# Kernel tuning notes

Measured on AMD Instinct MI355X. Metric: run time of the kernel, lower is better.

The kernel has to match this reference:

```python
"""One inference step of a 1-layer hybrid chunk-causal streaming encoder (Hymba-style parallel head groups).

Each layer is a single pre-RMSNorm mixer sub-layer. One combined input projection feeds two head groups:
  A) sliding-window GQA (16 q heads, 4 kv heads, head_dim 64) with QK-norm, NoPE and learned per-head
     attention sinks. The window of 128 frames is rounded to whole chunks: a frame in chunk c reads chunks c-2, c-1, c.
  B) GLA linear attention (4 heads, key dim 128, value dim 256) with a low-rank sigmoid forget gate
     (rank 16, temperature 16) and a per-token causal recurrence, evaluated in chunks of 64.
Each branch output is multiplied by its own SiLU gate path, the two are concatenated, and one output
projection is added to the residual stream.

Inputs:
  x_prompt  (BATCH, SEQ, D_MODEL)          first SEQ frames of BATCH new streams
  x_sample  (DEC_BATCH, DEC_SEQ, D_MODEL)  next frames of DEC_BATCH running streams (positions PAST_LEN..)
  cache_k, cache_v (DEPTH, DEC_BATCH, ATT_CACHE, N_KV, HEAD_DIM)  rolling window of the last
                   min(WINDOW, PAST_LEN) post-QK-norm keys / values
  state_gla (DEPTH, DEC_BATCH, N_GLA, GLA_DK, GLA_DV)  GLA recurrent state after PAST_LEN frames
  weights (leading DEPTH axis).

Returns the tuple:
  (y_prompt      (BATCH, SEQ, D_MODEL),
   y_sample      (DEC_BATCH, DEC_SEQ, D_MODEL),
   win_k_prompt  (DEPTH, BATCH, ATT_CACHE, N_KV, HEAD_DIM),
   win_v_prompt  (DEPTH, BATCH, ATT_CACHE, N_KV, HEAD_DIM),
   gla_prompt    (DEPTH, BATCH, N_GLA, GLA_DK, GLA_DV),
   win_k_sample  (DEPTH, DEC_BATCH, ATT_CACHE, N_KV, HEAD_DIM),
   win_v_sample  (DEPTH, DEC_BATCH, ATT_CACHE, N_KV, HEAD_DIM),
   gla_sample    (DEPTH, DEC_BATCH, N_GLA, GLA_DK, GLA_DV))
"""
import jax, jax.numpy as jnp
from jax import lax
import numpy as np

D_MODEL = 2048
BATCH = 8
SEQ = 4096
DEPTH = 1
DEC_BATCH = 16
DEC_SEQ = 16
PAST_LEN = 4096

CHUNK = 64
WINDOW = 128
WIN_CHUNKS = WINDOW // CHUNK
ATT_WIDTH = D_MODEL // 2
GLA_WIDTH = D_MODEL - ATT_WIDTH
HEAD_DIM = 64
N_HEADS = ATT_WIDTH // HEAD_DIM
N_KV = 4
GQA_REP = N_HEADS // N_KV
N_GLA = 4
GLA_DV = GLA_WIDTH // N_GLA
GLA_DK = GLA_DV // 2
GLA_KW = N_GLA * GLA_DK
GATE_RANK = 16
GATE_TAU = 16.0
EPS = 1e-6
ATT_SCALE = HEAD_DIM ** -0.5
ATT_CACHE = min(WINDOW, PAST_LEN)
IN_SIZES = (ATT_WIDTH, N_KV * HEAD_DIM, N_KV * HEAD_DIM, ATT_WIDTH,
            GLA_KW, GLA_KW, GLA_WIDTH, GLA_WIDTH, GATE_RANK)
IN_TOTAL = sum(IN_SIZES)
SPLITS = tuple(int(s) for s in np.cumsum(IN_SIZES)[:-1])


def rmsnorm(x, g):
    xf = x.astype(jnp.float32)
    y = xf * lax.rsqrt(jnp.mean(xf * xf, axis=-1, keepdims=True) + EPS)
    return (y * g.astype(jnp.float32)).astype(x.dtype)


def sink_softmax(s, sink):
    m = jnp.maximum(jnp.max(s, axis=-1, keepdims=True), sink)
    e = jnp.exp(s - m)
    return e / (jnp.sum(e, axis=-1, keepdims=True) + jnp.exp(sink - m))


def branch_inputs(x, norm_g, w_in, w_gate_up, b_gate, q_norm_g, k_norm_g):
    B, T, _ = x.shape
    xn = rmsnorm(x, norm_g)
    h = xn @ w_in
    qa, ka, va, ga, qg, kg, vg, gg, lr = jnp.split(h, SPLITS, axis=-1)
    qa = rmsnorm(qa.reshape(B, T, N_HEADS, HEAD_DIM), q_norm_g)
    ka = rmsnorm(ka.reshape(B, T, N_KV, HEAD_DIM), k_norm_g)
    va = va.reshape(B, T, N_KV, HEAD_DIM)
    qg = qg.reshape(B, T, N_GLA, GLA_DK) * (GLA_DK ** -0.5)
    kg = kg.reshape(B, T, N_GLA, GLA_DK)
    vg = vg.reshape(B, T, N_GLA, GLA_DV)
    log_a = jax.nn.log_sigmoid((lr @ w_gate_up + b_gate).astype(jnp.float32)) / GATE_TAU
    log_a = log_a.reshape(B, T, N_GLA, GLA_DK)
    return qa, ka, va, ga, qg, kg, vg, gg, log_a


def swa_prompt(q, k, v, sinks):
    B, S = q.shape[:2]
    n = S // CHUNK
    L = (WIN_CHUNKS + 1) * CHUNK
    qb = q.reshape(B, n, CHUNK, N_KV, GQA_REP, HEAD_DIM).astype(jnp.float32)
    pad = ((0, 0), (WINDOW, 0), (0, 0), (0, 0))
    kp = jnp.pad(k, pad).reshape(B, n + WIN_CHUNKS, CHUNK, N_KV, HEAD_DIM)
    vp = jnp.pad(v, pad).reshape(B, n + WIN_CHUNKS, CHUNK, N_KV, HEAD_DIM)
    kband = jnp.concatenate([kp[:, i:i + n] for i in range(WIN_CHUNKS + 1)], axis=2)
    vband = jnp.concatenate([vp[:, i:i + n] for i in range(WIN_CHUNKS + 1)], axis=2)
    key_pos = jnp.arange(n)[:, None] * CHUNK - WINDOW + jnp.arange(L)[None, :]
    valid = key_pos >= 0
    s = jnp.einsum('bnqgrd,bnkgd->bngrqk', qb, kband.astype(jnp.float32)) * ATT_SCALE
    s = jnp.where(valid[None, :, None, None, None, :], s, -jnp.inf)
    sink = sinks.astype(jnp.float32).reshape(N_KV, GQA_REP)[None, None, :, :, None, None]
    p = sink_softmax(s, sink)
    o = jnp.einsum('bngrqk,bnkgd->bnqgrd', p.astype(v.dtype), vband)
    return o.reshape(B, S, ATT_WIDTH)


def swa_sample(q, k_new, v_new, cache_k, cache_v, sinks):
    B, T = q.shape[:2]
    keys = jnp.concatenate([cache_k.astype(k_new.dtype), k_new], axis=1)
    vals = jnp.concatenate([cache_v.astype(v_new.dtype), v_new], axis=1)
    qg = q.reshape(B, T, N_KV, GQA_REP, HEAD_DIM).astype(jnp.float32)
    s = jnp.einsum('btgrd,bsgd->bgrts', qg, keys.astype(jnp.float32)) * ATT_SCALE
    sink = sinks.astype(jnp.float32).reshape(N_KV, GQA_REP)[None, :, :, None, None]
    p = sink_softmax(s, sink)
    o = jnp.einsum('bgrts,bsgd->btgrd', p.astype(vals.dtype), vals).reshape(B, T, ATT_WIDTH)
    return o, keys[:, -ATT_CACHE:], vals[:, -ATT_CACHE:]


def gla_scan(q, k, v, log_a, s0):
    B, T, H, _ = q.shape
    blk = min(CHUNK, T)
    n = T // blk

    def blocks(a):
        return jnp.moveaxis(a.astype(jnp.float32).reshape(B, n, blk, H, a.shape[-1]), 1, 0)

    causal = jnp.tril(jnp.ones((blk, blk), dtype=bool))

    def step(S, inp):
        qc, kc, vc, ac = inp
        bcum = jnp.cumsum(ac, axis=1)
        diff = bcum[:, :, None] - bcum[:, None, :]
        decay = jnp.exp(jnp.where(causal[None, :, :, None, None], diff, -jnp.inf))
        att = jnp.einsum('bijhd,bjhd->bhij', qc[:, :, None] * decay, kc)
        o = (jnp.einsum('bhij,bjhe->bihe', att, vc)
             + jnp.einsum('bihd,bhde->bihe', qc * jnp.exp(bcum), S))
        blast = bcum[:, -1]
        S = (jnp.exp(blast)[..., None] * S
             + jnp.einsum('bjhd,bjhe->bhde', kc * jnp.exp(blast[:, None] - bcum), vc))
        return S, o

    S, o = lax.scan(step, s0.astype(jnp.float32), (blocks(q), blocks(k), blocks(v), blocks(log_a)))
    o = jnp.moveaxis(o, 0, 1).reshape(B, T, H, v.shape[-1])
    return o, S


def merge(x, o_attn, ga, o_gla, gg, gla_norm_g, w_out):
    B, T, _ = x.shape
    o_gla = rmsnorm(o_gla.astype(x.dtype), gla_norm_g).reshape(B, T, GLA_WIDTH)
    mix = jnp.concatenate([o_attn * jax.nn.silu(ga), o_gla * jax.nn.silu(gg)], axis=-1)
    return x + mix @ w_out


def setup_inputs(seed: int = 0) -> dict:
    key = jax.random.key(seed)
    ks = jax.random.split(key, 16)
    f32 = jnp.float32
    nrm = jax.random.normal
    return {
        "x_prompt": nrm(ks[0], (BATCH, SEQ, D_MODEL), f32),
        "x_sample": nrm(ks[1], (DEC_BATCH, DEC_SEQ, D_MODEL), f32),
        "cache_k": nrm(ks[2], (DEPTH, DEC_BATCH, ATT_CACHE, N_KV, HEAD_DIM), f32),
        "cache_v": nrm(ks[3], (DEPTH, DEC_BATCH, ATT_CACHE, N_KV, HEAD_DIM), f32),
        "state_gla": nrm(ks[4], (DEPTH, DEC_BATCH, N_GLA, GLA_DK, GLA_DV), f32) * 0.5,
        "norm_g": 1.0 + 0.02 * nrm(ks[5], (DEPTH, D_MODEL), f32),
        "w_in": nrm(ks[6], (DEPTH, D_MODEL, IN_TOTAL), f32) * D_MODEL ** -0.5,
        "w_gate_up": nrm(ks[7], (DEPTH, GATE_RANK, GLA_KW), f32) * GATE_RANK ** -0.5,
        "b_gate": 0.1 * nrm(ks[8], (DEPTH, GLA_KW), f32),
        "q_norm_g": 1.0 + 0.02 * nrm(ks[9], (DEPTH, HEAD_DIM), f32),
        "k_norm_g": 1.0 + 0.02 * nrm(ks[10], (DEPTH, HEAD_DIM), f32),
        "sinks": 0.5 * nrm(ks[11], (DEPTH, N_HEADS), f32),
        "gla_norm_g": 1.0 + 0.02 * nrm(ks[12], (DEPTH, GLA_DV), f32),
        "w_out": nrm(ks[13], (DEPTH, ATT_WIDTH + GLA_WIDTH, D_MODEL), f32) * (ATT_WIDTH + GLA_WIDTH) ** -0.5,
    }


def reference(x_prompt, x_sample, cache_k, cache_v, state_gla, norm_g, w_in, w_gate_up, b_gate,
              q_norm_g, k_norm_g, sinks, gla_norm_g, w_out):
    h_p, h_s = x_prompt, x_sample
    pk, pv, ps, sk, sv, ss = [], [], [], [], [], []
    for l in range(DEPTH):
        qa, ka, va, ga, qg, kg, vg, gg, la = branch_inputs(
            h_p, norm_g[l], w_in[l], w_gate_up[l], b_gate[l], q_norm_g[l], k_norm_g[l])
        oa = swa_prompt(qa, ka, va, sinks[l])
        s0 = jnp.zeros((h_p.shape[0], N_GLA, GLA_DK, GLA_DV), jnp.float32)
        og, sg = gla_scan(qg, kg, vg, la, s0)
        h_p = merge(h_p, oa, ga, og, gg, gla_norm_g[l], w_out[l])
        pk.append(ka[:, -ATT_CACHE:])
        pv.append(va[:, -ATT_CACHE:])
        ps.append(sg.astype(state_gla.dtype))
        qa, ka, va, ga, qg, kg, vg, gg, la = branch_inputs(
            h_s, norm_g[l], w_in[l], w_gate_up[l], b_gate[l], q_norm_g[l], k_norm_g[l])
        oa, nk, nv = swa_sample(qa, ka, va, cache_k[l], cache_v[l], sinks[l])
        og, sg = gla_scan(qg, kg, vg, la, state_gla[l])
        h_s = merge(h_s, oa, ga, og, gg, gla_norm_g[l], w_out[l])
        sk.append(nk)
        sv.append(nv)
        ss.append(sg.astype(state_gla.dtype))
    return (h_p, h_s, jnp.stack(pk), jnp.stack(pv), jnp.stack(ps), jnp.stack(sk), jnp.stack(sv), jnp.stack(ss))
```

## Files before the change

kernel.hip:

```cpp
#include <hip/hip_runtime.h>
#include <hip/hip_cooperative_groups.h>
#include <cstdio>
#include <cstdint>
namespace cg = cooperative_groups;
namespace pg8 {
#define PG8_LAS __attribute__((address_space(3)))
typedef unsigned short bf16_t;
typedef short bf16x8 __attribute__((ext_vector_type(8)));
typedef float f32x4 __attribute__((ext_vector_type(4)));
typedef unsigned u32x4 __attribute__((ext_vector_type(4)));
constexpr int BM = 256, BK = 64, HALF = 128, HTB = HALF * BK * 2  , STAGE_BYTES = 8 * HTB, NXCD = 8, WGM = 8;

__host__ __device__ __forceinline__ int lds_byte(int r, int c) { const int st = (r >> 4) * 2 + (c >> 5), rr = r & 15, cc = c & 31, ob = rr * 64 + cc * 2; return st * 1024 + (ob ^ (((ob >> 9) & 1) << 5)); }
__host__ __device__ __forceinline__ void stage_rc(int b, int& R, int& C) { const int st = b / 1024, sb = b % 1024, swz = sb ^ (((sb >> 9) & 1) << 5); R = (st >> 1) * 16 + swz / 64; C = (st & 1) * 32 + (swz % 64) / 2; }
__host__ __device__ __forceinline__ int perm32(int rho) { const int n = rho >> 4, i = rho & 15; return 8 * (i >> 2) + 4 * n + (i & 3); }

struct Unit { int pm, pn; };
struct Gemm { const bf16_t* A; const bf16_t* Bt; int M, N, K; };

struct StaticOrder {
    int nM, nN, nwg, G, c;
    __host__ __device__ void init(int M, int N, int G_, int c_) { nM = M / BM; nN = N / BM; nwg = nM * nN; G = G_; c = c_; }
    __host__ __device__ bool next(int i, Unit& u) const {
        const long L = (long)i * G + c; if (L >= nwg) return false;
        int wgid = (int)L; { const int q = nwg / NXCD, r = nwg % NXCD, xcd = wgid % NXCD, off = wgid / NXCD; wgid = (xcd < r ? xcd * (q + 1) : r * (q + 1) + (xcd - r) * q) + off; }
        const int nig = WGM * nN, gid = wgid / nig, fm = gid * WGM, gsz = (nM - fm) < WGM ? (nM - fm) : WGM;
        u.pm = fm + ((wgid % nig) % gsz); u.pn = (wgid % nig) / gsz; return true;
    }
    __device__ __forceinline__ void a_ready(const Unit&) const {}
    __device__ __forceinline__ void done(const Unit&) const {}
};

__device__ __forceinline__ unsigned cvt_pk_bf16(float lo, float hi) { unsigned r; asm volatile("v_cvt_pk_bf16_f32 %0, %1, %2" : "=v"(r) : "v"(lo), "v"(hi)); return r; }
struct EpiH {
    static constexpr bool PERM = true, AFTER_DRAIN = false;
    bf16_t* O; int ldc;
    __device__ __forceinline__ void operator()(const f32x4 (&acc)[2][2][4][2], const Unit& u, int wr, int wc, int fr, int fq) const {
        const int row0 = u.pm * BM + wr * 64 + fr, col0 = u.pn * BM + wc * 32 + 8 * fq;
#pragma unroll
        for (int ai = 0; ai < 2; ++ai)
#pragma unroll
            for (int m = 0; m < 4; ++m) { bf16_t* rowp = O + (size_t)(row0 + ai * HALF + m * 16) * ldc + col0;
#pragma unroll
                for (int bj = 0; bj < 2; ++bj) { const f32x4 v0 = acc[ai][bj][m][0], v1 = acc[ai][bj][m][1];
                    u32x4 w; w.x = cvt_pk_bf16(v0[0], v0[1]); w.y = cvt_pk_bf16(v0[2], v0[3]); w.z = cvt_pk_bf16(v1[0], v1[1]); w.w = cvt_pk_bf16(v1[2], v1[3]);
                    *(u32x4*)(rowp + bj * HALF) = w; } }
    }
};
struct EpiRes {
    static constexpr bool PERM = false, AFTER_DRAIN = false;
    const float* xa; const float* xb; float* C; int split_pm;
    __device__ __forceinline__ void operator()(const f32x4 (&acc)[2][2][4][2], const Unit& u, int wr, int wc, int fr, int fq) const {
        const int lrow0 = wr * 64 + fr, col0 = u.pn * BM + wc * 32 + 4 * fq;
        const float* xt = (u.pm < split_pm) ? xa + (size_t)u.pm * BM * 2048 : xb + (size_t)(u.pm - split_pm) * BM * 2048;
        float* ct = C + (size_t)u.pm * BM * 2048;
#pragma unroll
        for (int ai = 0; ai < 2; ++ai)
#pragma unroll
            for (int m = 0; m < 4; ++m) { const size_t off = (size_t)(lrow0 + ai * HALF + m * 16) * 2048 + col0;
#pragma unroll
                for (int bj = 0; bj < 2; ++bj)
#pragma unroll
                    for (int n = 0; n < 2; ++n) *(f32x4*)(ct + off + bj * HALF + n * 16) = acc[ai][bj][m][n] + *(const f32x4*)(xt + off + bj * HALF + n * 16); }
    }
};
template <class Epi, class Sched, bool ALIGN_EPI = false, bool SP2 = false>
__device__ __forceinline__ void gemm_phase(PG8_LAS unsigned char* lds, const Gemm g, const Sched& S, const Epi& E) {
    int tid_ = threadIdx.x; asm volatile("" : "+v"(tid_));
    const int tid = tid_, wid = __builtin_amdgcn_readfirstlane(tid >> 6), lane = tid & 63, wr = wid >> 2, wc = wid & 3, fr = lane & 15, fq = lane >> 4;
    const int K = g.K, nt = K / BK;
    unsigned voffA[2], voffB[2];
#pragma unroll
    for (int i = 0; i < 2; ++i) { int R, C; stage_rc(tid * 16 + i * 8192, R, C); const int Rb = Epi::PERM ? ((R & ~31) + perm32(R & 31)) : R;
        voffA[i] = (unsigned)(R * K + C) * 2u; voffB[i] = (unsigned)(Rb * K + C) * 2u; }
    const size_t kstep = (size_t)(BK * 2);
    const size_t hstep = (size_t)HALF * K * 2;
    const size_t tstep = 2 * hstep;
    const unsigned ldsw = (unsigned)wid * 1024u;
    const int aoff = lds_byte(wr * 64 + fr, fq * 8), boff = lds_byte(wc * 32 + fr, fq * 8);
#define PG8_SA(b, h) (((b) * 2 + (h)) * HTB)
#define PG8_SB(b, h) ((4 + (b) * 2 + (h)) * HTB)
#define PG8_STAGE(bufoff, gbase, voff) do { _Pragma("unroll") for (int _i = 0; _i < 2; ++_i) \
        __builtin_amdgcn_global_load_lds((const unsigned*)((const char*)(gbase) + (voff)[_i]), (PG8_LAS unsigned*)(lds + (bufoff) + ldsw + _i * 8192), 16, 0, 0); } while (0)
#define PG8_LDA(dst, b, h) do { _Pragma("unroll") for (int m = 0; m < 4; ++m) _Pragma("unroll") for (int k = 0; k < 2; ++k) dst[m][k] = *(const PG8_LAS bf16x8*)(lds + PG8_SA(b, h) + aoff + m * 2048 + k * 1024); } while (0)
#define PG8_LDB(dst, b, h) do { _Pragma("unroll") for (int n = 0; n < 2; ++n) _Pragma("unroll") for (int k = 0; k < 2; ++k) dst[n][k] = *(const PG8_LAS bf16x8*)(lds + PG8_SB(b, h) + boff + n * 2048 + k * 1024); } while (0)
#define PG8_MMA(ai, bj, At, Bt) do { __builtin_amdgcn_s_setprio(1); _Pragma("unroll") for (int m = 0; m < 4; ++m) _Pragma("unroll") for (int n = 0; n < 2; ++n) _Pragma("unroll") for (int k = 0; k < 2; ++k) \
        acc[ai][bj][m][n] = __builtin_amdgcn_mfma_f32_16x16x32_bf16(Bt[n][k], At[m][k], acc[ai][bj][m][n], 0, 0, 0); __builtin_amdgcn_s_setprio(0); } while (0)
#define PG8_WAIT_V(n) asm volatile("s_waitcnt vmcnt(" #n ")" ::: "memory")
#define PG8_WAIT_L(n) asm volatile("s_waitcnt lgkmcnt(" #n ")" ::: "memory")
#define PG8_BAR __builtin_amdgcn_s_barrier()
#define PG8_SCHED __builtin_amdgcn_sched_barrier(0)
    Unit cur, nxt; int ui = 0;
    if (!S.next(0, cur)) return;
    f32x4 acc[2][2][4][2];
#pragma unroll
    for (int a = 0; a < 2; ++a)
#pragma unroll
        for (int b = 0; b < 2; ++b)
#pragma unroll
            for (int m = 0; m < 4; ++m)
#pragma unroll
                for (int n = 0; n < 2; ++n) acc[a][b][m][n] = (f32x4){0.f, 0.f, 0.f, 0.f};
    bf16x8 At[4][2], B0[2][2], B1[2][2];
    const char* cA = (const char*)g.A + (size_t)cur.pm * tstep; const char* cB = (const char*)g.Bt + (size_t)cur.pn * tstep;
    S.a_ready(cur);
    if constexpr (SP2) {
        PG8_STAGE(PG8_SB(0, 0), cB, voffB); PG8_STAGE(PG8_SB(0, 1), cB + hstep, voffB); PG8_STAGE(PG8_SA(0, 0), cA, voffA); PG8_STAGE(PG8_SA(0, 1), cA + hstep, voffA);
        if (wr == 1) PG8_BAR;
        PG8_WAIT_V(2); PG8_BAR;
        PG8_STAGE(PG8_SB(1, 0), cB + kstep, voffB); PG8_STAGE(PG8_SA(1, 0), cA + kstep, voffA); PG8_STAGE(PG8_SB(1, 1), cB + hstep + kstep, voffB);
        PG8_WAIT_V(6); PG8_BAR;
    } else {
        PG8_STAGE(PG8_SB(0, 0), cB, voffB); PG8_STAGE(PG8_SA(0, 0), cA, voffA); PG8_STAGE(PG8_SB(0, 1), cB + hstep, voffB); PG8_STAGE(PG8_SA(0, 1), cA + hstep, voffA);
        if (wr == 1) PG8_BAR;
        PG8_WAIT_V(4); PG8_BAR;
        PG8_STAGE(PG8_SB(1, 0), cB + kstep, voffB); PG8_STAGE(PG8_SA(1, 0), cA + kstep, voffA); PG8_STAGE(PG8_SB(1, 1), cB + hstep + kstep, voffB);
        PG8_WAIT_V(6); PG8_BAR;
    }
    for (;;) {
        const bool has_next = S.next(ui + 1, nxt);
        const char* nA = has_next ? (const char*)g.A + (size_t)nxt.pm * tstep : cA; const char* nB = has_next ? (const char*)g.Bt + (size_t)nxt.pn * tstep : cB;
        for (int t = 0; t < nt; t += 2) {
            const bool last = (t == nt - 2);
            const char* a1 = cA + (size_t)(t + 1) * kstep;
            const char* a2 = last ? nA : cA + (size_t)(t + 2) * kstep; const char* b2 = last ? nB : cB + (size_t)(t + 2) * kstep;
            const char* a3 = a2 + kstep; const char* b3 = b2 + kstep;
            if (last && has_next) S.a_ready(nxt);
            if constexpr (SP2) {
            PG8_LDB(B0, 0, 0); PG8_LDB(B1, 0, 1); PG8_SCHED; PG8_LDA(At, 0, 0); PG8_STAGE(PG8_SA(1, 1), a1 + hstep, voffA);
            PG8_WAIT_V(8); PG8_WAIT_L(0); PG8_BAR; PG8_MMA(0, 0, At, B0); PG8_MMA(0, 1, At, B1); PG8_BAR; PG8_SCHED;
            PG8_LDA(At, 0, 1); PG8_STAGE(PG8_SB(0, 0), b2, voffB); PG8_STAGE(PG8_SB(0, 1), b2 + hstep, voffB); PG8_STAGE(PG8_SA(0, 0), a2, voffA);
            PG8_WAIT_V(8); PG8_WAIT_L(0); PG8_BAR; PG8_MMA(1, 0, At, B0); PG8_MMA(1, 1, At, B1); PG8_BAR; PG8_SCHED;
            PG8_LDB(B0, 1, 0); PG8_LDB(B1, 1, 1); PG8_SCHED; PG8_LDA(At, 1, 0); PG8_STAGE(PG8_SA(0, 1), a2 + hstep, voffA);
            PG8_WAIT_V(8); PG8_WAIT_L(0); PG8_BAR; PG8_MMA(0, 0, At, B0); PG8_MMA(0, 1, At, B1); PG8_BAR; PG8_SCHED;
            PG8_LDA(At, 1, 1); PG8_STAGE(PG8_SB(1, 0), b3, voffB); PG8_STAGE(PG8_SB(1, 1), b3 + hstep, voffB); PG8_STAGE(PG8_SA(1, 0), a3, voffA);
            PG8_WAIT_V(8); PG8_WAIT_L(0); PG8_BAR; PG8_MMA(1, 0, At, B0); PG8_MMA(1, 1, At, B1); PG8_BAR; PG8_SCHED;
            } else {
            PG8_LDB(B0, 0, 0); PG8_SCHED; PG8_LDA(At, 0, 0); PG8_STAGE(PG8_SA(1, 1), a1 + hstep, voffA);
            PG8_WAIT_L(8); PG8_BAR; PG8_WAIT_L(0); PG8_MMA(0, 0, At, B0); PG8_BAR; PG8_SCHED;
            PG8_LDB(B1, 0, 1); PG8_STAGE(PG8_SB(0, 0), b2, voffB);
            PG8_BAR; PG8_WAIT_L(0); PG8_MMA(0, 1, At, B1); PG8_BAR;
            PG8_LDA(At, 0, 1); PG8_STAGE(PG8_SA(0, 0), a2, voffA);
            PG8_BAR; PG8_WAIT_L(0); PG8_MMA(1, 0, At, B0); PG8_BAR; PG8_SCHED;
            PG8_STAGE(PG8_SB(0, 1), b2 + hstep, voffB);
            PG8_WAIT_V(6); PG8_BAR; PG8_MMA(1, 1, At, B1); PG8_BAR;
            PG8_LDB(B0, 1, 0); PG8_SCHED; PG8_LDA(At, 1, 0); PG8_STAGE(PG8_SA(0, 1), a2 + hstep, voffA);
            PG8_WAIT_L(8); PG8_BAR; PG8_WAIT_L(0); PG8_MMA(0, 0, At, B0); PG8_BAR; PG8_SCHED;
            PG8_LDB(B1, 1, 1); PG8_STAGE(PG8_SB(1, 0), b3, voffB);
            PG8_BAR; PG8_WAIT_L(0); PG8_MMA(0, 1, At, B1); PG8_BAR;
            PG8_LDA(At, 1, 1); PG8_STAGE(PG8_SA(1, 0), a3, voffA);
            PG8_BAR; PG8_WAIT_L(0); PG8_MMA(1, 0, At, B0); PG8_BAR; PG8_SCHED;
            PG8_STAGE(PG8_SB(1, 1), b3 + hstep, voffB);
            PG8_WAIT_V(6); PG8_BAR; PG8_MMA(1, 1, At, B1); PG8_BAR;
            }
        }
        if constexpr (ALIGN_EPI) { if (wr == 0) PG8_BAR; }
        if constexpr (!Epi::AFTER_DRAIN) { E(acc, cur, wr, wc, fr, fq); S.done(cur); }
        if (!has_next) break;
#pragma unroll
        for (int a = 0; a < 2; ++a)
#pragma unroll
            for (int b = 0; b < 2; ++b)
#pragma unroll
                for (int m = 0; m < 4; ++m)
#pragma unroll
                    for (int n = 0; n < 2; ++n) acc[a][b][m][n] = (f32x4){0.f, 0.f, 0.f, 0.f};
        cur = nxt; cA = nA; cB = nB; ++ui;
        if constexpr (ALIGN_EPI) { if (wr == 1) PG8_BAR; }
    }
    PG8_WAIT_V(0);
    if constexpr (!ALIGN_EPI) { if (wr == 0) PG8_BAR; }
    PG8_BAR;
    if constexpr (Epi::AFTER_DRAIN) { E.fused(acc, cur, wr, wc, fr, fq, lds, wid, lane); S.done(cur); }
#undef PG8_SA
#undef PG8_SB
#undef PG8_STAGE
#undef PG8_LDA
#undef PG8_LDB
#undef PG8_MMA
#undef PG8_WAIT_V
#undef PG8_WAIT_L
#undef PG8_BAR
#undef PG8_SCHED
}
}
#define LAS __attribute__((address_space(3)))
#define DI __device__ __forceinline__
typedef unsigned short bf16;
typedef short bf16x8 __attribute__((ext_vector_type(8)));
typedef float f32x4 __attribute__((ext_vector_type(4)));
typedef float f32x16 __attribute__((ext_vector_type(16)));
typedef unsigned u32x4 __attribute__((ext_vector_type(4)));
typedef unsigned u32x2 __attribute__((ext_vector_type(2)));
typedef float f32x2_t __attribute__((ext_vector_type(2)));
typedef __bf16 bf16x2_t __attribute__((ext_vector_type(2)));

constexpr int DM = 2048, NB = 8, SEQL = 4096, DECB = 16, DECS = 16;
constexpr int MP = NB * SEQL, MS = DECB * DECS, MT = MP + MS;
constexpr int NIN = 5648, LDH = 5888;
constexpr int C_QA = 0, C_KA = 1024, C_VA = 1280, C_GA = 1536, C_QG = 2560, C_KG = 3072, C_VG = 3584, C_GG = 4608, C_LR = 5632;
constexpr float EPS = 1e-6f;
constexpr size_t MiB = 1u << 20;
constexpr size_t WS_WG = 0, WS_WO = 24 * MiB, WS_XB = 32 * MiB, WS_MIX = 161 * MiB, WS_H = 290 * MiB, WS_L = 662 * MiB, WS_D = 694 * MiB, WS_KT = 695 * MiB, WS_DV = 728 * MiB, WS_END = 730 * MiB;
static_assert(WS_H + (size_t)MT * LDH * 2 <= WS_L && (size_t)LDH * DM * 2 <= WS_WO && WS_XB + (size_t)MT * DM * 2 <= WS_MIX && WS_MIX + (size_t)MT * DM * 2 <= WS_H, "ws map");
constexpr size_t O_YP = 0, O_YS = (size_t)MP * DM, O_WKP = O_YS + (size_t)MS * DM, O_WVP = O_WKP + 262144, O_GP = O_WVP + 262144,
                 O_WKS = O_GP + 1048576, O_WVS = O_WKS + 524288, O_GS = O_WVS + 524288, O_END = O_GS + 2097152;
constexpr int LDS_BYTES = 155648;
constexpr int NTHREADS = 512;

struct Params {
    const float *x_p, *x_s, *cache_k, *cache_v, *state, *norm_g, *w_in, *w_gu, *b_gate, *qng, *kng, *sinks, *gng, *w_out;
    float* out; unsigned char* ws;
};

DI unsigned pk2(float lo, float hi) { f32x2_t v = {lo, hi}; bf16x2_t b = __builtin_convertvector(v, bf16x2_t); return __builtin_bit_cast(unsigned, b); }
DI float bflo(unsigned u) { return __uint_as_float(u << 16); }
DI float bfhi(unsigned u) { return __uint_as_float(u & 0xffff0000u); }
DI float wave_sum(float v) {
#pragma unroll
    for (int o = 1; o < 64; o <<= 1) v += __shfl_xor(v, o);
    return v;
}
DI float silu(float x) { return x / (1.f + __expf(-x)); }
#define BAR_LDS() do { asm volatile("s_waitcnt lgkmcnt(0)" ::: "memory"); __builtin_amdgcn_s_barrier(); asm volatile("" ::: "memory"); } while (0)
#define MFMA32(a, b, c) __builtin_amdgcn_mfma_f32_32x32x16_bf16((a), (b), (c), 0, 0, 0)
DI f32x16 zero16() { f32x16 z;
#pragma unroll
    for (int i = 0; i < 16; ++i) z[i] = 0.f;
    return z; }
template <int S> DI bf16x8 pack_step(const f32x16& x) {
    u32x4 p; p.x = pk2(x[8 * S + 0], x[8 * S + 1]); p.y = pk2(x[8 * S + 2], x[8 * S + 3]); p.z = pk2(x[8 * S + 4], x[8 * S + 5]); p.w = pk2(x[8 * S + 6], x[8 * S + 7]);
    return __builtin_bit_cast(bf16x8, p);
}
DI bf16x8 lds_b128(LAS const unsigned char* p) { return *(LAS const bf16x8*)p; }
DI bf16x8 lds_2xb64(LAS const unsigned char* p0, LAS const unsigned char* p1) {
    const u32x2 a = *(LAS const u32x2*)p0, b = *(LAS const u32x2*)p1; u32x4 r; r.x = a.x; r.y = a.y; r.z = b.x; r.w = b.y; return __builtin_bit_cast(bf16x8, r);
}

DI void p0_transpose_item(const float* W, const float* rs, int K, int N, bf16* WT, LAS float* scr, int item, int lane) {
    const int nblk = (N + 31) / 32, kb = item / nblk, nb = item % nblk, k0 = 64 * kb, n0 = 32 * nb;
#pragma unroll 8
    for (int i = 0; i < 32; ++i) { const int kk = 2 * i + (lane >> 5), n = n0 + (lane & 31);
        float v = (n < N) ? W[(size_t)(k0 + kk) * N + n] : 0.f; if (rs) v *= rs[k0 + kk];
        scr[kk * 33 + (lane & 31)] = v; }
    asm volatile("s_waitcnt lgkmcnt(0)" ::: "memory");
    const int c = lane & 7;
#pragma unroll
    for (int j = 0; j < 4; ++j) { const int n = (lane >> 3) + 8 * j; LAS const float* s = scr + (8 * c) * 33 + n;
        u32x4 o; o.x = pk2(s[0 * 33], s[1 * 33]); o.y = pk2(s[2 * 33], s[3 * 33]); o.z = pk2(s[4 * 33], s[5 * 33]); o.w = pk2(s[6 * 33], s[7 * 33]);
        *(u32x4*)(WT + (size_t)(n0 + n) * K + k0 + 8 * c) = o; }
    asm volatile("s_waitcnt lgkmcnt(0)" ::: "memory");
}
DI void p0_prologue(const Params& P, LAS unsigned char* lds, int tid) {
    const int lane = tid & 63, wave = tid >> 6, G = gridDim.x;
    const int gw = blockIdx.x * 8 + wave, NGW = G * 8;
    LAS float* scr = (LAS float*)(lds + wave * 16384);
    bf16* WG = (bf16*)(P.ws + WS_WG); bf16* WO = (bf16*)(P.ws + WS_WO); bf16* XB = (bf16*)(P.ws + WS_XB);
    constexpr int I_IN = (DM / 64) * ((NIN + 31) / 32), I_OUT = (DM / 64) * (DM / 32);
    for (int it = gw; it < I_IN + I_OUT; it += NGW) {
        if (it < I_IN) p0_transpose_item(P.w_in, P.norm_g, DM, NIN, WG, scr, it, lane);
        else p0_transpose_item(P.w_out, nullptr, DM, DM, WO, scr, it - I_IN, lane);
    }
    { const size_t n16 = (size_t)(LDH - 5664) * DM * 2 / 16; u32x4* z = (u32x4*)(WG + (size_t)5664 * DM);
      for (size_t i = (size_t)blockIdx.x * NTHREADS + tid; i < n16; i += (size_t)G * NTHREADS) z[i] = (u32x4){0u, 0u, 0u, 0u}; }
    for (int r = gw; r < MT; r += NGW) {
        const float* src = (r < MP) ? P.x_p + (size_t)r * DM : P.x_s + (size_t)(r - MP) * DM;
        const f32x4* xr = (const f32x4*)src + lane;
        f32x4 v[8]; float s = 0.f;
#pragma unroll
        for (int j = 0; j < 8; ++j) { v[j] = xr[64 * j]; s += (v[j].x * v[j].x + v[j].y * v[j].y) + (v[j].z * v[j].z + v[j].w * v[j].w); }
        const float rstd = rsqrtf(wave_sum(s) * (1.f / DM) + EPS);
        u32x2* o8 = (u32x2*)(XB + (size_t)r * DM) + lane;
#pragma unroll
        for (int j = 0; j < 8; ++j) { u32x2 w; w.x = pk2(v[j].x * rstd, v[j].y * rstd); w.y = pk2(v[j].z * rstd, v[j].w * rstd); o8[64 * j] = w; }
    }
}
DI void load8_h(const bf16* p, float (&v)[8]) { const u32x4 r = *(const u32x4*)p; v[0] = bflo(r.x); v[1] = bfhi(r.x); v[2] = bflo(r.y); v[3] = bfhi(r.y); v[4] = bflo(r.z); v[5] = bfhi(r.z); v[6] = bflo(r.w); v[7] = bfhi(r.w); }
DI void load8_f(const float* p, float (&v)[8]) { const f32x4 a = *(const f32x4*)p, b = *(const f32x4*)(p + 4); v[0] = a.x; v[1] = a.y; v[2] = a.z; v[3] = a.w; v[4] = b.x; v[5] = b.y; v[6] = b.z; v[7] = b.w; }
DI void store8_f(float* p, const float (&v)[8]) { *(f32x4*)p = (f32x4){v[0], v[1], v[2], v[3]}; *(f32x4*)(p + 4) = (f32x4){v[4], v[5], v[6], v[7]}; }
DI void norm8(float (&v)[8], const float* g, int part, float extra) {
    float ss = 0.f;
#pragma unroll
    for (int i = 0; i < 8; ++i) ss += v[i] * v[i];
    ss += __shfl_xor(ss, 1); ss += __shfl_xor(ss, 2); ss += __shfl_xor(ss, 4);
    const float rs = rsqrtf(ss * (1.f / 64.f) + EPS) * extra;
    const f32x4 g0 = *(const f32x4*)(g + part * 8), g1 = *(const f32x4*)(g + part * 8 + 4);
    v[0] *= rs * g0.x; v[1] *= rs * g0.y; v[2] *= rs * g0.z; v[3] *= rs * g0.w; v[4] *= rs * g1.x; v[5] *= rs * g1.y; v[6] *= rs * g1.z; v[7] *= rs * g1.w;
}
DI void win_items(const Params& P, int tid) {
    const bf16* H = (const bf16*)(P.ws + WS_H);
    const int ngrp = 4096 + 8192;
    for (int gt = blockIdx.x * NTHREADS + tid; gt < ((ngrp * 8 + 63) & ~63); gt += gridDim.x * NTHREADS) {
        int grp = gt >> 3; const int part = gt & 7; const bool act = grp < ngrp; if (!act) grp = 0;
        float kv[8], vv[8]; float* ok; float* ov; bool do_norm = true;
        if (grp < 4096) { const int b = grp >> 9, j = (grp >> 2) & 127, g = grp & 3; const size_t hrow = (size_t)b * SEQL + (SEQL - 128) + j;
            load8_h(H + hrow * LDH + C_KA + g * 64 + part * 8, kv); load8_h(H + hrow * LDH + C_VA + g * 64 + part * 8, vv);
            const size_t o = ((size_t)(b * 128 + j) * 4 + g) * 64 + part * 8; ok = P.out + O_WKP + o; ov = P.out + O_WVP + o; }
        else { const int s = grp - 4096, b = s >> 9, j = (s >> 2) & 127, g = s & 3;
            const size_t o = ((size_t)(b * 128 + j) * 4 + g) * 64 + part * 8; ok = P.out + O_WKS + o; ov = P.out + O_WVS + o;
            if (j < 112) { const size_t ci = ((size_t)(b * 128 + j + 16) * 4 + g) * 64 + part * 8; load8_f(P.cache_k + ci, kv); load8_f(P.cache_v + ci, vv); do_norm = false; }
            else { const size_t hrow = (size_t)MP + b * DECS + (j - 112);
                load8_h(H + hrow * LDH + C_KA + g * 64 + part * 8, kv); load8_h(H + hrow * LDH + C_VA + g * 64 + part * 8, vv); } }
        float kn[8];
#pragma unroll
        for (int i = 0; i < 8; ++i) kn[i] = kv[i];
        norm8(kn, P.kng, part, 1.f);
        if (do_norm) {
#pragma unroll
            for (int i = 0; i < 8; ++i) kv[i] = kn[i]; }
        if (act) { store8_f(ok, kv); store8_f(ov, vv); }
    }
}

constexpr int AK_STRIDE = 144, AV_STRIDE = 400, AO_STRIDE = 144;
constexpr int A_K_OFF = 0, A_V_OFF = 192 * AK_STRIDE  , A_O_OFF = A_V_OFF + 64 * AV_STRIDE  , A_END = A_O_OFF + 8 * 32 * AO_STRIDE  ;
static_assert(A_END <= LDS_BYTES, "attention LDS");
DI void att_unit(const Params& P, LAS unsigned char* lds, int tid, int u) {
    asm volatile("" : "+v"(tid));
    const bf16* H = (const bf16*)(P.ws + WS_H); bf16* MIX = (bf16*)(P.ws + WS_MIX);
    const int lane = tid & 63, w = tid >> 6, r32 = lane & 31, hh = lane >> 5;
    const bool sample = u >= 2048;
    int b, c, g; if (!sample) { b = u >> 8; c = (u >> 2) & 63; g = u & 3; } else { const int v = u - 2048; b = v >> 2; c = 0; g = v & 3; }
    const int j_lo = sample ? 0 : ((c >= 2) ? 0 : (2 - c) * 64), j_hi = sample ? 144 : 192;
    const size_t krow0 = sample ? (size_t)MP + b * DECS - 128 : (size_t)b * SEQL + (size_t)(c - 2) * 64;
#pragma unroll
    for (int i = 0; i < 3; ++i) { const int p = tid + NTHREADS * i, key = p >> 3, part = p & 7;
        const bool valid = key >= j_lo && key < j_hi, cached = sample && key < 128;
        float kv[8];
#pragma unroll
        for (int e = 0; e < 8; ++e) kv[e] = 0.f;
        if (valid) { if (cached) load8_f(P.cache_k + ((size_t)(b * 128 + key) * 4 + g) * 64 + part * 8, kv); else load8_h(H + (krow0 + key) * LDH + C_KA + g * 64 + part * 8, kv); }
        float kn[8];
#pragma unroll
        for (int e = 0; e < 8; ++e) kn[e] = kv[e];
        norm8(kn, P.kng, part, 1.f);
        if (!cached) {
#pragma unroll
            for (int e = 0; e < 8; ++e) kv[e] = kn[e]; }
        u32x4 o; o.x = pk2(kv[0], kv[1]); o.y = pk2(kv[2], kv[3]); o.z = pk2(kv[4], kv[5]); o.w = pk2(kv[6], kv[7]);
        *(LAS u32x4*)(lds + A_K_OFF + key * AK_STRIDE + part * 16) = o; }
#pragma unroll
    for (int it = 0; it < 2; ++it) { const int q = tid + NTHREADS * it;
        if (q < 768) { const int kp = q % 96, part = q / 96; float v0[8], v1[8];
#pragma unroll
            for (int e = 0; e < 8; ++e) { v0[e] = 0.f; v1[e] = 0.f; }
            const int k0 = 2 * kp, k1 = 2 * kp + 1;
            if (k0 >= j_lo && k0 < j_hi) { if (sample && k0 < 128) load8_f(P.cache_v + ((size_t)(b * 128 + k0) * 4 + g) * 64 + part * 8, v0); else load8_h(H + (krow0 + k0) * LDH + C_VA + g * 64 + part * 8, v0); }
            if (k1 >= j_lo && k1 < j_hi) { if (sample && k1 < 128) load8_f(P.cache_v + ((size_t)(b * 128 + k1) * 4 + g) * 64 + part * 8, v1); else load8_h(H + (krow0 + k1) * LDH + C_VA + g * 64 + part * 8, v1); }
#pragma unroll
            for (int e = 0; e < 8; ++e) *(LAS unsigned*)(lds + A_V_OFF + (8 * part + e) * AV_STRIDE + kp * 4) = pk2(v0[e], v1[e]); } }
    const int r = w >> 1, th = w & 1, tl = 32 * th + r32, hq = g * 4 + r;
    const bool qvalid = sample ? (tl < DECS) : true;
    const size_t qrow = sample ? (size_t)MP + b * DECS + (qvalid ? tl : 0) : (size_t)b * SEQL + (size_t)c * 64 + tl;
    bf16x8 qf[4];
    { float qv[4][8]; float ss = 0.f;
#pragma unroll
      for (int s = 0; s < 4; ++s) { load8_h(H + qrow * LDH + C_QA + hq * 64 + 16 * s + 8 * hh, qv[s]);
#pragma unroll
// ... 319 lines not shown
            if (fr_ < g.T) { const bf16* hr_ = H + (rb_ + fr_) * LDH + g.hd * 128 + pc_ * 8; qdr[i_] = *(const u32x4*)(hr_ + C_QG); kdr[i_] = *(const u32x4*)(hr_ + C_KG); } \
            ktr[i_] = *(const u32x4*)(KT + ((size_t)cid_ * 128 + (p_ >> 3)) * 64 + (p_ & 7) * 8); } \
        if (tid < 32) dvr = *(const f32x4*)(DVB + (size_t)cid_ * 128 + tid * 4); \
        GLA_ISSUE_V(CH); } while (0)
    SCAN_ISSUE(g.c_begin);
    for (int c = g.c_begin; c < g.c_begin + g.nchunks; ++c) {
        const size_t rowb = g.row0 + (size_t)c * 64;
#pragma unroll
        for (int i = 0; i < 2; ++i) { const int p = tid + NTHREADS * i, fr = p >> 4, pc = p & 15;
            *(LAS u32x4*)(lds + G_QD + fr * GQ_STRIDE + pc * 16) = qdr[i]; *(LAS u32x4*)(lds + G_KD + fr * GQ_STRIDE + pc * 16) = kdr[i];
            *(LAS u32x4*)(lds + G_KT + (p >> 3) * GT_STRIDE + (p & 7) * 16) = ktr[i]; }
        if (tid < 32) *(LAS f32x4*)(lds + G_DV + tid * 16) = dvr;
        gla_put_vt(lds, tid, vraw);
        const bool more = c + 1 < g.c_begin + g.nchunks;
        if (more) SCAN_ISSUE(c + 1);
        BAR_LDS();
        if (w < 3) { const int it = (w >= 1), jt = (w == 2);
            f32x16 a = zero16();
#pragma unroll
            for (int s = 0; s < 8; ++s) a = MFMA32(lds_b128(lds + G_KD + (32 * jt + r32) * GQ_STRIDE + (16 * s + 8 * hh) * 2), lds_b128(lds + G_QD + (32 * it + r32) * GQ_STRIDE + (16 * s + 8 * hh) * 2), a);
            const int i = 32 * it + r32;
#pragma unroll
            for (int q4 = 0; q4 < 4; ++q4) { float v[4];
#pragma unroll
                for (int e = 0; e < 4; ++e) { const int j = 32 * jt + 8 * q4 + 4 * hh + e; v[e] = (j <= i) ? a[4 * q4 + e] : 0.f; }
                *(LAS u32x2*)(lds + G_ATT + i * GT_STRIDE + (32 * jt + 8 * q4 + 4 * hh) * 2) = (u32x2){pk2(v[0], v[1]), pk2(v[2], v[3])}; } }
        else if (w == 3) {
#pragma unroll
            for (int q4 = 0; q4 < 4; ++q4) *(LAS u32x2*)(lds + G_ATT + r32 * GT_STRIDE + (32 + 8 * q4 + 4 * hh) * 2) = (u32x2){0u, 0u}; }
        BAR_LDS();
#pragma unroll
        for (int it = 0; it < 2; ++it) { f32x16 oacc = zero16();
#pragma unroll
          for (int mt = 0; mt < 4; ++mt) {
            const bf16x8 s0 = pack_step<0>(S[mt]), s1 = pack_step<1>(S[mt]);
            LAS const unsigned char* qb = lds + G_QD + (32 * it + r32) * GQ_STRIDE + (32 * mt + 4 * hh) * 2;
            oacc = MFMA32(s0, lds_2xb64(qb, qb + 16), oacc);
            oacc = MFMA32(s1, lds_2xb64(qb + 32, qb + 48), oacc); }
#pragma unroll
          for (int s = 0; s < 4; ++s) oacc = MFMA32(lds_b128(lds + G_VT + (32 * w + r32) * GT_STRIDE + (16 * s + 8 * hh) * 2), lds_b128(lds + G_ATT + (32 * it + r32) * GT_STRIDE + (16 * s + 8 * hh) * 2), oacc);
#pragma unroll
          for (int q4 = 0; q4 < 4; ++q4)
            *(LAS u32x2*)(lds + G_OST + (32 * it + r32) * GO_STRIDE + (32 * w + 8 * q4 + 4 * hh) * 2) = (u32x2){pk2(oacc[4 * q4], oacc[4 * q4 + 1]), pk2(oacc[4 * q4 + 2], oacc[4 * q4 + 3])}; }
        gla_state_update(lds, S, w, r32, hh);
        u32x4 ggraw[4];
        { const int i = tid >> 3, part = tid & 7;
#pragma unroll
          for (int q = 0; q < 4; ++q) { ggraw[q] = (u32x4){0u, 0u, 0u, 0u}; if (i < g.T) ggraw[q] = *(const u32x4*)(H + (rowb + i) * LDH + C_GG + g.hd * 256 + (8 * q + part) * 8); } }
        BAR_LDS();
        { const int i = tid >> 3, part = tid & 7; float ov[4][8]; float ss = 0.f;
#pragma unroll
          for (int q = 0; q < 4; ++q) { const u32x4 rv = *(LAS const u32x4*)(lds + G_OST + i * GO_STRIDE + (8 * q + part) * 16);
              ov[q][0] = bflo(rv.x); ov[q][1] = bfhi(rv.x); ov[q][2] = bflo(rv.y); ov[q][3] = bfhi(rv.y); ov[q][4] = bflo(rv.z); ov[q][5] = bfhi(rv.z); ov[q][6] = bflo(rv.w); ov[q][7] = bfhi(rv.w);
#pragma unroll
              for (int e = 0; e < 8; ++e) ss += ov[q][e] * ov[q][e]; }
          ss += __shfl_xor(ss, 1); ss += __shfl_xor(ss, 2); ss += __shfl_xor(ss, 4);
          const float rs = rsqrtf(ss * (1.f / 256.f) + EPS);
          if (i < g.T) { const size_t hrow = rowb + i;
#pragma unroll
              for (int q = 0; q < 4; ++q) { const int cq = 8 * q + part; const u32x4 gr = ggraw[q];
                  const f32x4 n0 = *(LAS const f32x4*)(lds + G_GN + cq * 32), n1 = *(LAS const f32x4*)(lds + G_GN + cq * 32 + 16);
                  u32x4 o; o.x = pk2(ov[q][0] * rs * n0.x * silu(bflo(gr.x)), ov[q][1] * rs * n0.y * silu(bfhi(gr.x))); o.y = pk2(ov[q][2] * rs * n0.z * silu(bflo(gr.y)), ov[q][3] * rs * n0.w * silu(bfhi(gr.y)));
                  o.z = pk2(ov[q][4] * rs * n1.x * silu(bflo(gr.z)), ov[q][5] * rs * n1.y * silu(bfhi(gr.z))); o.w = pk2(ov[q][6] * rs * n1.z * silu(bflo(gr.w)), ov[q][7] * rs * n1.w * silu(bfhi(gr.w)));
                  *(u32x4*)(MIX + hrow * DM + 1024 + g.hd * 256 + cq * 8) = o; } } }
    }
#undef SCAN_ISSUE
    if (g.sample || g.grp == 7) {
        float* so = P.out + (g.sample ? O_GS : O_GP) + ((size_t)g.bh * 128) * 256 + 32 * w + r32;
#pragma unroll
        for (int mt = 0; mt < 4; ++mt)
#pragma unroll
            for (int e = 0; e < 16; ++e) so[(size_t)(32 * mt + 8 * (e >> 2) + 4 * hh + (e & 3)) * 256] = S[mt][e];
    }
    __syncthreads();
}
#undef GLA_ISSUE_V
__global__ void __launch_bounds__(NTHREADS, 2) hymba_fwd(Params P) {
    extern __shared__ __attribute__((aligned(16))) unsigned char smem[];
    LAS unsigned char* lds = (LAS unsigned char*)smem;
    cg::grid_group grid = cg::this_grid();
    const int tid = threadIdx.x, G = gridDim.x, blk = blockIdx.x;
    bf16* WG = (bf16*)(P.ws + WS_WG); bf16* WO = (bf16*)(P.ws + WS_WO); bf16* XB = (bf16*)(P.ws + WS_XB); bf16* MIX = (bf16*)(P.ws + WS_MIX); bf16* H = (bf16*)(P.ws + WS_H);

    p0_prologue(P, lds, tid);
    grid.sync();

    { pg8::Gemm g{XB, WG, MT, LDH, DM}; pg8::StaticOrder S; S.init(MT, LDH, G, blk);
      pg8::EpiH E{H, LDH};
      pg8::gemm_phase<pg8::EpiH, pg8::StaticOrder, true, true>(lds, g, S, E); }
    grid.sync();

    win_items(P, tid);
#pragma unroll 1
    for (int it = blk; it < 320; it += G) { gla_prep(P, lds, tid, (it < 256) ? ((it & 31) * 8 + (it >> 5)) : it); __syncthreads(); }
    grid.sync();
#pragma unroll 1
    for (int it = blk; it < 320; it += G) gla_scan(P, lds, tid, (it < 256) ? ((it & 31) * 8 + (it >> 5)) : it);
    att_loop(P, lds, tid, blk, G, 2048);
#pragma unroll 1
    for (int u = 2048 + blk; u < 2048 + 64; u += G) { att_unit(P, lds, tid, u); __syncthreads(); }
    grid.sync();

    { pg8::Gemm g{MIX, WO, MT, DM, DM}; pg8::StaticOrder S; S.init(MT, DM, G, blk);
      pg8::EpiRes E{P.x_p, P.x_s, P.out, MP / 256};
      pg8::gemm_phase<pg8::EpiRes, pg8::StaticOrder, true, true>(lds, g, S, E); }
}

extern "C" void kernel_launch(void* const* d_in, const int* in_sizes, int n_in, void* d_out, int out_size, void* d_ws, size_t ws_size, hipStream_t stream) {
    static int grid_blocks = 0;
    if (grid_blocks == 0) {
        if (n_in != 14 || (size_t)out_size != O_END || ws_size < WS_END) { fprintf(stderr, "kernel_launch: unexpected shapes: n_in %d out %d ws %zu (need %zu)\n", n_in, out_size, ws_size, (size_t)WS_END); grid_blocks = -1; return; }
        int dev = 0, cus = 0, per_cu = 0;
        hipGetDevice(&dev);
        hipDeviceGetAttribute(&cus, hipDeviceAttributeMultiprocessorCount, dev);
        if (hipFuncSetAttribute((const void*)hymba_fwd, hipFuncAttributeMaxDynamicSharedMemorySize, LDS_BYTES) != hipSuccess) { fprintf(stderr, "kernel_launch: hipFuncSetAttribute failed\n"); grid_blocks = -1; return; }
        if (hipOccupancyMaxActiveBlocksPerMultiprocessor(&per_cu, (const void*)hymba_fwd, NTHREADS, LDS_BYTES) != hipSuccess || per_cu < 1) { fprintf(stderr, "kernel_launch: occupancy query says %d blocks per CU\n", per_cu); per_cu = 1; }
        (void)hipGetLastError();
        grid_blocks = cus;
        fprintf(stderr, "kernel_launch: %d CUs, %d blocks/CU by the occupancy query, grid %d\n", cus, per_cu, grid_blocks);
    }
    if (grid_blocks < 0) return;
    Params p{};
    p.x_p = (const float*)d_in[0]; p.x_s = (const float*)d_in[1]; p.cache_k = (const float*)d_in[2]; p.cache_v = (const float*)d_in[3]; p.state = (const float*)d_in[4];
    p.norm_g = (const float*)d_in[5]; p.w_in = (const float*)d_in[6]; p.w_gu = (const float*)d_in[7]; p.b_gate = (const float*)d_in[8]; p.qng = (const float*)d_in[9];
    p.kng = (const float*)d_in[10]; p.sinks = (const float*)d_in[11]; p.gng = (const float*)d_in[12]; p.w_out = (const float*)d_in[13];
    p.out = (float*)d_out; p.ws = (unsigned char*)d_ws;
    void* args[] = {&p};
    hipError_t e = hipLaunchCooperativeKernel((const void*)hymba_fwd, dim3(grid_blocks), dim3(NTHREADS), args, LDS_BYTES, stream);
    if (e != hipSuccess) fprintf(stderr, "kernel_launch: cooperative launch failed: %s (grid %d)\n", hipGetErrorString(e), grid_blocks);
}
```

Baseline: 1.461 ms.

## Replace grid syncs with hierarchical per-XCD barrier and preload residual into accumulators

Three of the grid-wide cooperative syncs are replaced by a custom two-level barrier. Blocks first arrive on a per-XCD counter, and only the last arriver on each XCD touches a global top-level counter. This is meant to cut the cost of global synchronisation across the chiplets. Separately, the output GEMM now loads the residual input into the accumulators at tile start instead of reading it in the epilogue, so that load is moved off the store path. The custom barrier relies on atomics, an XCC_ID register read, spin timeouts and a zeroed control area in the workspace. It adds correctness risk if the counters are not reset before blocks start spinning.

```diff
diff --git a/kernel.hip b/kernel.hip
--- a/kernel.hip
+++ b/kernel.hip
@@ -35,6 +35,16 @@
 struct EpiH {
     static constexpr bool PERM = true, AFTER_DRAIN = false;
     bf16_t* O; int ldc;
+    __device__ __forceinline__ void init(f32x4 (&acc)[2][2][4][2], const Unit&, int, int, int, int) const {
+#pragma unroll
+        for (int a = 0; a < 2; ++a)
+#pragma unroll
+            for (int b = 0; b < 2; ++b)
+#pragma unroll
+                for (int m = 0; m < 4; ++m)
+#pragma unroll
+                    for (int n = 0; n < 2; ++n) acc[a][b][m][n] = (f32x4){0.f, 0.f, 0.f, 0.f};
+    }
     __device__ __forceinline__ void operator()(const f32x4 (&acc)[2][2][4][2], const Unit& u, int wr, int wc, int fr, int fq) const {
         const int row0 = u.pm * BM + wr * 64 + fr, col0 = u.pn * BM + wc * 32 + 8 * fq;
 #pragma unroll
@@ -50,9 +60,20 @@
 struct EpiRes {
     static constexpr bool PERM = false, AFTER_DRAIN = false;
     const float* xa; const float* xb; float* C; int split_pm;
+    __device__ __forceinline__ void init(f32x4 (&acc)[2][2][4][2], const Unit& u, int wr, int wc, int fr, int fq) const {
+        const int lrow0 = wr * 64 + fr, col0 = u.pn * BM + wc * 32 + 4 * fq;
+        const float* xt = (u.pm < split_pm) ? xa + (size_t)u.pm * BM * 2048 : xb + (size_t)(u.pm - split_pm) * BM * 2048;
+#pragma unroll
+        for (int ai = 0; ai < 2; ++ai)
+#pragma unroll
+            for (int m = 0; m < 4; ++m) { const size_t off = (size_t)(lrow0 + ai * HALF + m * 16) * 2048 + col0;
+#pragma unroll
+                for (int bj = 0; bj < 2; ++bj)
+#pragma unroll
+                    for (int n = 0; n < 2; ++n) acc[ai][bj][m][n] = *(const f32x4*)(xt + off + bj * HALF + n * 16); }
+    }
     __device__ __forceinline__ void operator()(const f32x4 (&acc)[2][2][4][2], const Unit& u, int wr, int wc, int fr, int fq) const {
         const int lrow0 = wr * 64 + fr, col0 = u.pn * BM + wc * 32 + 4 * fq;
-        const float* xt = (u.pm < split_pm) ? xa + (size_t)u.pm * BM * 2048 : xb + (size_t)(u.pm - split_pm) * BM * 2048;
         float* ct = C + (size_t)u.pm * BM * 2048;
 #pragma unroll
         for (int ai = 0; ai < 2; ++ai)
@@ -61,8 +82,14 @@
 #pragma unroll
                 for (int bj = 0; bj < 2; ++bj)
 #pragma unroll
-                    for (int n = 0; n < 2; ++n) *(f32x4*)(ct + off + bj * HALF + n * 16) = acc[ai][bj][m][n] + *(const f32x4*)(xt + off + bj * HALF + n * 16); }
-    }
+                    for (int n = 0; n < 2; ++n) *(f32x4*)(ct + off + bj * HALF + n * 16) = acc[ai][bj][m][n]; }
+    }
+};
+struct OneUnit {
+    int pm, pn;
+    __device__ __forceinline__ bool next(int i, Unit& u) const { if (i != 0) return false; u.pm = pm; u.pn = pn; return true; }
+    __device__ __forceinline__ void a_ready(const Unit&) const {}
+    __device__ __forceinline__ void done(const Unit&) const {}
 };
 template <class Epi, class Sched, bool ALIGN_EPI = false, bool SP2 = false>
 __device__ __forceinline__ void gemm_phase(PG8_LAS unsigned char* lds, const Gemm g, const Sched& S, const Epi& E) {
@@ -93,14 +120,7 @@
     Unit cur, nxt; int ui = 0;
     if (!S.next(0, cur)) return;
     f32x4 acc[2][2][4][2];
-#pragma unroll
-    for (int a = 0; a < 2; ++a)
-#pragma unroll
-        for (int b = 0; b < 2; ++b)
-#pragma unroll
-            for (int m = 0; m < 4; ++m)
-#pragma unroll
-                for (int n = 0; n < 2; ++n) acc[a][b][m][n] = (f32x4){0.f, 0.f, 0.f, 0.f};
+    E.init(acc, cur, wr, wc, fr, fq);
     bf16x8 At[4][2], B0[2][2], B1[2][2];
     const char* cA = (const char*)g.A + (size_t)cur.pm * tstep; const char* cB = (const char*)g.Bt + (size_t)cur.pn * tstep;
     S.a_ready(cur);
@@ -157,14 +177,7 @@
         if constexpr (ALIGN_EPI) { if (wr == 0) PG8_BAR; }
         if constexpr (!Epi::AFTER_DRAIN) { E(acc, cur, wr, wc, fr, fq); S.done(cur); }
         if (!has_next) break;
-#pragma unroll
-        for (int a = 0; a < 2; ++a)
-#pragma unroll
-            for (int b = 0; b < 2; ++b)
-#pragma unroll
-                for (int m = 0; m < 4; ++m)
-#pragma unroll
-                    for (int n = 0; n < 2; ++n) acc[a][b][m][n] = (f32x4){0.f, 0.f, 0.f, 0.f};
+        E.init(acc, nxt, wr, wc, fr, fq);
         cur = nxt; cA = nA; cB = nB; ++ui;
         if constexpr (ALIGN_EPI) { if (wr == 1) PG8_BAR; }
     }
@@ -201,12 +214,13 @@
 constexpr int C_QA = 0, C_KA = 1024, C_VA = 1280, C_GA = 1536, C_QG = 2560, C_KG = 3072, C_VG = 3584, C_GG = 4608, C_LR = 5632;
 constexpr float EPS = 1e-6f;
 constexpr size_t MiB = 1u << 20;
-constexpr size_t WS_WG = 0, WS_WO = 24 * MiB, WS_XB = 32 * MiB, WS_MIX = 161 * MiB, WS_H = 290 * MiB, WS_L = 662 * MiB, WS_D = 694 * MiB, WS_KT = 695 * MiB, WS_DV = 728 * MiB, WS_END = 730 * MiB;
+constexpr size_t WS_WG = 0, WS_WO = 24 * MiB, WS_XB = 32 * MiB, WS_MIX = 161 * MiB, WS_H = 290 * MiB, WS_L = 662 * MiB, WS_D = 694 * MiB, WS_KT = 695 * MiB, WS_DV = 728 * MiB, WS_CTL = 730 * MiB, WS_END = 731 * MiB;
 static_assert(WS_H + (size_t)MT * LDH * 2 <= WS_L && (size_t)LDH * DM * 2 <= WS_WO && WS_XB + (size_t)MT * DM * 2 <= WS_MIX && WS_MIX + (size_t)MT * DM * 2 <= WS_H, "ws map");
 constexpr size_t O_YP = 0, O_YS = (size_t)MP * DM, O_WKP = O_YS + (size_t)MS * DM, O_WVP = O_WKP + 262144, O_GP = O_WVP + 262144,
                  O_WKS = O_GP + 1048576, O_WVS = O_WKS + 524288, O_GS = O_WVS + 524288, O_END = O_GS + 2097152;
 constexpr int LDS_BYTES = 155648;
 constexpr int NTHREADS = 512;
+constexpr int LDS_ST_OFF = LDS_BYTES - 64;
 
 struct Params {
     const float *x_p, *x_s, *cache_k, *cache_v, *state, *norm_g, *w_in, *w_gu, *b_gate, *qng, *kng, *sinks, *gng, *w_out;
@@ -274,6 +288,73 @@
 #pragma unroll
         for (int j = 0; j < 8; ++j) { u32x2 w; w.x = pk2(v[j].x * rstd, v[j].y * rstd); w.y = pk2(v[j].z * rstd, v[j].w * rstd); o8[64 * j] = w; }
     }
+}
+#define XB_TMO      128
+#define XB_XCNT(j)  (256  + 64 * (j))
+#define XB_XSUB(j)  (1280 + 64 * (j))
+#define XB_XGEN(j)  (2304 + 64 * (j))
+#define XB_TOP      3328
+#define XB_TOPGEN   3392
+#define XCD_BAR_WORDS 3456
+#define XB_SPIN_CAP (1u << 18)
+
+__device__ __forceinline__ unsigned xb_ld(unsigned* p)              { return __hip_atomic_load(p, __ATOMIC_RELAXED, __HIP_MEMORY_SCOPE_AGENT); }
+__device__ __forceinline__ unsigned xb_add(unsigned* p, unsigned v) { return __hip_atomic_fetch_add(p, v, __ATOMIC_RELAXED, __HIP_MEMORY_SCOPE_AGENT); }
+__device__ __forceinline__ unsigned xb_xcc_id() { return (unsigned)__builtin_amdgcn_s_getreg((3 << 11) | 20) & 0xFu; }
+#define XB_SPIN(cond, bar) do { unsigned _sp = 0; while (cond) { __builtin_amdgcn_s_sleep(1); \
+    if ((++_sp & 255u) == 0u) { if (xb_ld(&(bar)[XB_TMO])) break; if (_sp > XB_SPIN_CAP) { atomicAdd(&(bar)[XB_TMO], 1u); break; } } } } while (0)
+
+struct XcdBarrier {
+    unsigned* bar; unsigned x;
+    volatile LAS unsigned* st;
+};
+
+__device__ __forceinline__ XcdBarrier xcd_barrier_post(unsigned* bar, volatile LAS unsigned* st) {
+    XcdBarrier b; b.bar = bar; b.x = xb_xcc_id(); b.st = st;
+    if (threadIdx.x == 0) (void)xb_add(&bar[XB_XCNT(b.x)], 1u);
+    return b;
+}
+__device__ __forceinline__ void xcd_barrier_complete(unsigned* bar, unsigned x, unsigned& nloc, unsigned& nx) {
+    const unsigned G = gridDim.x * gridDim.y * gridDim.z;
+    unsigned sum, cnt, mine, sp = 0u;
+    for (;;) {
+        sum = 0u; cnt = 0u; mine = 0u;
+#pragma unroll
+        for (unsigned j = 0; j < 16; ++j) { const unsigned c = xb_ld(&bar[XB_XCNT(j)]); sum += c; cnt += (c > 0u) ? 1u : 0u; mine = (j == x) ? c : mine; }
+        if (sum == G) break;
+        __builtin_amdgcn_s_sleep(1);
+        if ((++sp & 255u) == 0u) { if (xb_ld(&bar[XB_TMO])) break; if (sp > XB_SPIN_CAP) { atomicAdd(&bar[XB_TMO], 1u); break; } }
+    }
+    nloc = mine > 0u ? mine : 1u; nx = cnt > 0u ? cnt : 1u;
+}
+
+__device__ __forceinline__ void xcd_barrier(const XcdBarrier& b) {
+    asm volatile("s_waitcnt vmcnt(0)" ::: "memory");
+    __syncthreads();
+    if (threadIdx.x == 0) {
+        unsigned* bar = b.bar;
+        __builtin_amdgcn_s_waitcnt(0);
+        unsigned nloc = b.st[0], nx = b.st[1];
+        if (nloc == 0u) { xcd_barrier_complete(bar, b.x, nloc, nx); b.st[0] = nloc; b.st[1] = nx; }
+        const unsigned old = xb_add(&bar[XB_XSUB(b.x)], 1u);
+        const unsigned gen = old / nloc;
+        if (old + 1u == (gen + 1u) * nloc) {
+            __builtin_amdgcn_fence(__ATOMIC_RELEASE, "agent");
+            asm volatile("s_waitcnt vmcnt(0)" ::: "memory");
+            const unsigned og = xb_add(&bar[XB_TOP], 1u);
+            const unsigned tg = og / nx;
+            if (og + 1u == (tg + 1u) * nx) xb_add(&bar[XB_TOPGEN], 1u);
+            else XB_SPIN(xb_ld(&bar[XB_TOPGEN]) == tg, bar);
+            __builtin_amdgcn_fence(__ATOMIC_ACQUIRE, "agent");
+            xb_add(&bar[XB_XGEN(b.x)], 1u);
+            asm volatile("s_waitcnt vmcnt(0)" ::: "memory");
+        } else {
+            XB_SPIN(xb_ld(&bar[XB_XGEN(b.x)]) == gen, bar);
+            __builtin_amdgcn_fence(__ATOMIC_ACQUIRE, "agent");
+            asm volatile("s_waitcnt vmcnt(0)" ::: "memory");
+        }
+    }
+    __syncthreads();
 }
 DI void load8_h(const bf16* p, float (&v)[8]) { const u32x4 r = *(const u32x4*)p; v[0] = bflo(r.x); v[1] = bfhi(r.x); v[2] = bflo(r.y); v[3] = bfhi(r.y); v[4] = bflo(r.z); v[5] = bfhi(r.z); v[6] = bflo(r.w); v[7] = bfhi(r.w); }
 DI void load8_f(const float* p, float (&v)[8]) { const f32x4 a = *(const f32x4*)p, b = *(const f32x4*)(p + 4); v[0] = a.x; v[1] = a.y; v[2] = a.z; v[3] = a.w; v[4] = b.x; v[5] = b.y; v[6] = b.z; v[7] = b.w; }
@@ -759,24 +840,28 @@
     const int tid = threadIdx.x, G = gridDim.x, blk = blockIdx.x;
     bf16* WG = (bf16*)(P.ws + WS_WG); bf16* WO = (bf16*)(P.ws + WS_WO); bf16* XB = (bf16*)(P.ws + WS_XB); bf16* MIX = (bf16*)(P.ws + WS_MIX); bf16* H = (bf16*)(P.ws + WS_H);
 
+    unsigned* barw = (unsigned*)(P.ws + WS_CTL);
+    if (blk == 0) for (int i = tid; i < XCD_BAR_WORDS; i += NTHREADS) barw[i] = 0u;
+    if (tid < 16) *(LAS unsigned*)(lds + LDS_ST_OFF + tid * 4) = 0u;
     p0_prologue(P, lds, tid);
     grid.sync();
+    XcdBarrier xb = xcd_barrier_post(barw, (volatile LAS unsigned*)(lds + LDS_ST_OFF));
 
     { pg8::Gemm g{XB, WG, MT, LDH, DM}; pg8::StaticOrder S; S.init(MT, LDH, G, blk);
       pg8::EpiH E{H, LDH};
       pg8::gemm_phase<pg8::EpiH, pg8::StaticOrder, true, true>(lds, g, S, E); }
-    grid.sync();
+    xcd_barrier(xb);
 
     win_items(P, tid);
 #pragma unroll 1
     for (int it = blk; it < 320; it += G) { gla_prep(P, lds, tid, (it < 256) ? ((it & 31) * 8 + (it >> 5)) : it); __syncthreads(); }
-    grid.sync();
+    xcd_barrier(xb);
 #pragma unroll 1
     for (int it = blk; it < 320; it += G) gla_scan(P, lds, tid, (it < 256) ? ((it & 31) * 8 + (it >> 5)) : it);
     att_loop(P, lds, tid, blk, G, 2048);
 #pragma unroll 1
     for (int u = 2048 + blk; u < 2048 + 64; u += G) { att_unit(P, lds, tid, u); __syncthreads(); }
-    grid.sync();
+    xcd_barrier(xb);
 
     { pg8::Gemm g{MIX, WO, MT, DM, DM}; pg8::StaticOrder S; S.init(MT, DM, G, blk);
       pg8::EpiRes E{P.x_p, P.x_s, P.out, MP / 256};
```

New measurement: 1.396 ms. -4.4%, faster.
